# Kernel tuning notes

Hardware: AMD Instinct MI355X
Metric: run time of the kernel (lower is better)

Reference implementation:

```python
"""One layer of a hybrid autoregressive decoder trunk.

Layer (sandwich RMSNorm around every sub-layer, macaron half-step FFNs):
  x = x + 1/2 * PostNorm(SwiGLU_1(PreNorm(x)))
  x = x +       PostNorm(Mixer(PreNorm(x)))
  x = x + 1/2 * PostNorm(SwiGLU_2(PreNorm(x)))
Mixer = parallel head groups (Hymba style) behind ONE combined input projection:
  columns [0:512)     -> multi-scale causal pooling mixer (PoolFormer style), 4 channel groups,
                         trailing windows 2/4/8/16 via cumulative sums, minus the token,
                         per-group linear map, per-channel scale
  columns [512:1280)  -> sliding-window (128) GQA with per-head attention sinks (gpt-oss style),
                         8 query heads / 2 kv heads, head_dim 64, partial rotary (first 16 dims,
                         theta 500000), computed in banded 128-query blocks
  each group output is RMS-normalised, concatenated (1024 wide) and mapped by ONE output projection.
Inputs: x (BATCH, SEQ, D_MODEL) float32, positions (BATCH, SEQ) int32, per-layer weights stacked on a
leading DEPTH axis. Output: (BATCH, SEQ, D_MODEL).
"""
import jax, jax.numpy as jnp
from jax import lax

D_MODEL = 1024
BATCH = 4
SEQ = 8192
DEPTH = 1

POOL_WINDOWS = (2, 4, 8, 16)
POOL_WIDTH = D_MODEL // 2
POOL_GROUP = POOL_WIDTH // len(POOL_WINDOWS)
HEAD_DIM = 64
N_HEADS = (D_MODEL // 2) // HEAD_DIM
N_KV_HEADS = 2
ATTN_WIDTH = N_HEADS * HEAD_DIM
KV_WIDTH = N_KV_HEADS * HEAD_DIM
WINDOW = 128
BLOCK = 128
ROPE_THETA = 500000.0
ROT_DIM = HEAD_DIM // 4
MIX_WIDTH = POOL_WIDTH + ATTN_WIDTH
IN_WIDTH = POOL_WIDTH + ATTN_WIDTH + 2 * KV_WIDTH
D_FF = 2816
EPS = 1e-6
NEG_INF = -1e30


def rms_norm(x, g):
    xf = x.astype(jnp.float32)
    y = xf * lax.rsqrt(jnp.mean(xf * xf, axis=-1, keepdims=True) + EPS)
    return (y * g.astype(jnp.float32)).astype(x.dtype)


def swiglu(h, w_gu, w_down):
    gate, up = jnp.split(h @ w_gu, 2, axis=-1)
    return (jax.nn.silu(gate) * up) @ w_down


def pool_mix(u, w_pool, pool_scale):
    B, S, C = u.shape
    uf = u.astype(jnp.float32)
    cs = jnp.concatenate([jnp.zeros((B, 1, C), jnp.float32), jnp.cumsum(uf, axis=1)], axis=1)
    t = jnp.arange(S)
    outs = []
    for g, w in enumerate(POOL_WINDOWS):
        lo, hi = g * POOL_GROUP, (g + 1) * POOL_GROUP
        start = jnp.maximum(t + 1 - w, 0)
        cnt = (t + 1 - start).astype(jnp.float32)
        csg = cs[:, :, lo:hi]
        mean = (csg[:, 1:] - csg[:, start]) / cnt[None, :, None]
        outs.append(mean - uf[:, :, lo:hi])
    d = jnp.stack(outs, axis=2).astype(u.dtype)
    y = jnp.einsum('bsgc,gcd->bsgd', d, w_pool).reshape(B, S, POOL_WIDTH)
    return y * pool_scale


def apply_partial_rope(x, cos, sin):
    half = ROT_DIM // 2
    x1, x2 = x[..., :half], x[..., half:ROT_DIM]
    rot = jnp.concatenate([x1 * cos - x2 * sin, x2 * cos + x1 * sin], axis=-1)
    return jnp.concatenate([rot, x[..., ROT_DIM:]], axis=-1)


def swa_with_sinks(q, k, v, sinks):
    B, S = q.shape[0], q.shape[1]
    nb = S // BLOCK
    G = N_HEADS // N_KV_HEADS
    qb = q.reshape(B, nb, BLOCK, N_KV_HEADS, G, HEAD_DIM)
    pad = ((0, 0), (BLOCK, 0), (0, 0), (0, 0))
    kp = jnp.pad(k, pad).reshape(B, nb + 1, BLOCK, N_KV_HEADS, HEAD_DIM)
    vp = jnp.pad(v, pad).reshape(B, nb + 1, BLOCK, N_KV_HEADS, HEAD_DIM)
    kb = jnp.concatenate([kp[:, :-1], kp[:, 1:]], axis=2)
    vb = jnp.concatenate([vp[:, :-1], vp[:, 1:]], axis=2)
    s = jnp.einsum('bnqkgd,bnjkd->bnkgqj', qb, kb,
                   preferred_element_type=jnp.float32) * (HEAD_DIM ** -0.5)
    qi = jnp.arange(BLOCK)[:, None]
    kj = jnp.arange(2 * BLOCK)[None, :]
    diff = qi + BLOCK - kj
    band = (diff >= 0) & (diff < WINDOW)
    key_abs = jnp.arange(nb)[:, None] * BLOCK - BLOCK + kj
    valid = band[None] & (key_abs >= 0)[:, None, :]
    s = jnp.where(valid[None, :, None, None], s, NEG_INF)
    sink = jnp.broadcast_to(sinks.astype(jnp.float32).reshape(1, 1, N_KV_HEADS, G, 1, 1),
                            s.shape[:-1] + (1,))
    p = jax.nn.softmax(jnp.concatenate([s, sink], axis=-1), axis=-1)[..., :-1]
    o = jnp.einsum('bnkgqj,bnjkd->bnqkgd', p.astype(v.dtype), vb)
    return o.reshape(B, S, ATTN_WIDTH)


def token_mixer(h, cos, sin, w_in, w_pool, pool_scale, sinks, g_pool, g_attn, w_out):
    B, S, _ = h.shape
    z = h @ w_in
    u = z[..., :POOL_WIDTH]
    q = z[..., POOL_WIDTH:MIX_WIDTH].reshape(B, S, N_HEADS, HEAD_DIM)
    k = z[..., MIX_WIDTH:MIX_WIDTH + KV_WIDTH].reshape(B, S, N_KV_HEADS, HEAD_DIM)
    v = z[..., MIX_WIDTH + KV_WIDTH:].reshape(B, S, N_KV_HEADS, HEAD_DIM)
    pool_out = pool_mix(u, w_pool, pool_scale)
    q = apply_partial_rope(q, cos, sin)
    k = apply_partial_rope(k, cos, sin)
    attn_out = swa_with_sinks(q, k, v, sinks)
    y = jnp.concatenate([rms_norm(pool_out, g_pool), rms_norm(attn_out, g_attn)], axis=-1)
    return y @ w_out


def setup_inputs(seed: int = 0) -> dict:
    key = jax.random.key(seed)
    ks = jax.random.split(key, 24)
    f32 = jnp.float32

    def w(k, shape, fan_in):
        return jax.random.normal(k, shape, f32) * fan_in ** -0.5

    def gain(k, n):
        return 1.0 + 0.05 * jax.random.normal(k, (DEPTH, n), f32)

    x = jax.random.normal(ks[0], (BATCH, SEQ, D_MODEL), f32)
    offset = jax.random.randint(ks[1], (BATCH, 1), 0, 4096, jnp.int32)
    positions = offset + jnp.arange(SEQ, dtype=jnp.int32)[None, :]
    return {
        "x": x,
        "positions": positions,
        "ffn1_pre": gain(ks[2], D_MODEL),
        "ffn1_w_gu": w(ks[3], (DEPTH, D_MODEL, 2 * D_FF), D_MODEL),
        "ffn1_w_down": w(ks[4], (DEPTH, D_FF, D_MODEL), D_FF),
        "ffn1_post": gain(ks[5], D_MODEL),
        "mix_pre": gain(ks[6], D_MODEL),
        "w_in": w(ks[7], (DEPTH, D_MODEL, IN_WIDTH), D_MODEL),
        "w_pool": w(ks[8], (DEPTH, len(POOL_WINDOWS), POOL_GROUP, POOL_GROUP), POOL_GROUP),
        "pool_scale": 0.5 + 0.05 * jax.random.normal(ks[9], (DEPTH, POOL_WIDTH), f32),
        "sinks": 0.5 * jax.random.normal(ks[10], (DEPTH, N_HEADS), f32),
        "g_pool": gain(ks[11], POOL_WIDTH),
        "g_attn": gain(ks[12], ATTN_WIDTH),
        "w_out": w(ks[13], (DEPTH, MIX_WIDTH, D_MODEL), MIX_WIDTH),
        "mix_post": gain(ks[14], D_MODEL),
        "ffn2_pre": gain(ks[15], D_MODEL),
        "ffn2_w_gu": w(ks[16], (DEPTH, D_MODEL, 2 * D_FF), D_MODEL),
        "ffn2_w_down": w(ks[17], (DEPTH, D_FF, D_MODEL), D_FF),
        "ffn2_post": gain(ks[18], D_MODEL),
    }


def reference(x, positions, ffn1_pre, ffn1_w_gu, ffn1_w_down, ffn1_post,
              mix_pre, w_in, w_pool, pool_scale, sinks, g_pool, g_attn, w_out, mix_post,
              ffn2_pre, ffn2_w_gu, ffn2_w_down, ffn2_post):
    inv_freq = ROPE_THETA ** (-jnp.arange(0, ROT_DIM, 2, dtype=jnp.float32) / ROT_DIM)
    ang = positions.astype(jnp.float32)[..., None] * inv_freq
    cos = jnp.cos(ang)[:, :, None, :].astype(x.dtype)
    sin = jnp.sin(ang)[:, :, None, :].astype(x.dtype)
    for l in range(DEPTH):
        h = swiglu(rms_norm(x, ffn1_pre[l]), ffn1_w_gu[l], ffn1_w_down[l])
        x = x + 0.5 * rms_norm(h, ffn1_post[l])
        h = token_mixer(rms_norm(x, mix_pre[l]), cos, sin, w_in[l], w_pool[l], pool_scale[l],
                        sinks[l], g_pool[l], g_attn[l], w_out[l])
        x = x + rms_norm(h, mix_post[l])
        h = swiglu(rms_norm(x, ffn2_pre[l]), ffn2_w_gu[l], ffn2_w_down[l])
        x = x + 0.5 * rms_norm(h, ffn2_post[l])
    return x
```

## Files before the change

### kernel.hip

```cpp
#include <hip/hip_runtime.h>
#include <hip/hip_cooperative_groups.h>
#include <cstdio>
#include <cstdint>
namespace cg = cooperative_groups;
namespace pg8 {
#define PG8_LAS __attribute__((address_space(3)))
typedef unsigned short bf16_t;
typedef short bf16x8 __attribute__((ext_vector_type(8)));
typedef float f32x4 __attribute__((ext_vector_type(4)));
typedef unsigned u32x4 __attribute__((ext_vector_type(4)));
constexpr int BM = 256, BK = 64, HALF = 128, HTB = HALF * BK * 2  , STAGE_BYTES = 8 * HTB, NXCD = 8, WGM = 8;

__host__ __device__ __forceinline__ int lds_byte(int r, int c) { const int st = (r >> 4) * 2 + (c >> 5), rr = r & 15, cc = c & 31, ob = rr * 64 + cc * 2; return st * 1024 + (ob ^ (((ob >> 9) & 1) << 5)); }
__host__ __device__ __forceinline__ void stage_rc(int b, int& R, int& C) { const int st = b / 1024, sb = b % 1024, swz = sb ^ (((sb >> 9) & 1) << 5); R = (st >> 1) * 16 + swz / 64; C = (st & 1) * 32 + (swz % 64) / 2; }
__host__ __device__ __forceinline__ int perm32(int rho) { const int n = rho >> 4, i = rho & 15; return 8 * (i >> 2) + 4 * n + (i & 3); }

struct Unit { int pm, pn; };
struct Gemm { const bf16_t* A; const bf16_t* Bt; int M, N, K; };

struct StaticOrder {
    int nM, nN, nwg, G, c;
    __host__ __device__ void init(int M, int N, int G_, int c_) { nM = M / BM; nN = N / BM; nwg = nM * nN; G = G_; c = c_; }
    __host__ __device__ bool next(int i, Unit& u) const {
        const long L = (long)i * G + c; if (L >= nwg) return false;
// ... 46 lines not shown
__device__ __forceinline__ float silu_mul(float g, float u) { const float e = __builtin_amdgcn_exp2f(-1.4426950408889634f * g); return g * __builtin_amdgcn_rcpf(1.0f + e) * u; }

struct EpiSwiGLU {
    static constexpr bool PERM = true, AFTER_DRAIN = false;
    bf16_t* O; int ldc;
    __device__ __forceinline__ void operator()(const f32x4 (&acc)[2][2][4][2], const Unit& u, int wr, int wc, int fr, int fq) const {
        const int row0 = u.pm * BM + wr * 64 + fr, col0 = u.pn * HALF + wc * 32 + 8 * fq;
#pragma unroll
        for (int ai = 0; ai < 2; ++ai)
#pragma unroll
            for (int m = 0; m < 4; ++m) { bf16_t* rowp = O + (size_t)(row0 + ai * HALF + m * 16) * ldc + col0;
                const f32x4 g0 = acc[ai][0][m][0], g1 = acc[ai][0][m][1], u0 = acc[ai][1][m][0], u1 = acc[ai][1][m][1];
                u32x4 w; w.x = cvtpk(silu_mul(g0[0], u0[0]), silu_mul(g0[1], u0[1])); w.y = cvtpk(silu_mul(g0[2], u0[2]), silu_mul(g0[3], u0[3]));
                w.z = cvtpk(silu_mul(g1[0], u1[0]), silu_mul(g1[1], u1[1])); w.w = cvtpk(silu_mul(g1[2], u1[2]), silu_mul(g1[3], u1[3]));
                *(u32x4*)rowp = w; }
    }
};
struct EpiZ {
    static constexpr bool PERM = true, AFTER_DRAIN = false;
    bf16_t* Z; bf16_t* Vt; const float* cs; float qscale; int seq;
    __device__ __forceinline__ void operator()(const f32x4 (&acc)[2][2][4][2], const Unit& u, int wr, int wc, int fr, int fq) const {
        const int row0 = u.pm * BM + wr * 64 + fr, cl = wc * 32 + 8 * fq;
#pragma unroll
        for (int bj = 0; bj < 2; ++bj) {
            const int colh = u.pn * BM + bj * HALF;
            const bool isV = (colh == 1152);
            const bool rope = (colh >= 512) && (colh < 1152) && ((wc & 1) == 0) && (fq < 2);
            const float sc = (colh >= 512 && colh < 1024) ? qscale : 1.0f;
#pragma unroll
            for (int ai = 0; ai < 2; ++ai)
// ... 130 lines not shown
#undef PG8_LDB
#undef PG8_MMA
#undef PG8_WAIT_V
#undef PG8_WAIT_L
#undef PG8_BAR
#undef PG8_SCHED
}
}
constexpr int BATCH = 4, SEQ = 8192, D = 1024, M = BATCH * SEQ, FF = 2816, NGU = 2 * FF, NIN = 1280, NBLK = M / 128, NB_SEQ = SEQ / 128;
constexpr float EPS = 1e-6f;
constexpr float QSCALE = 0.125f * 1.4426950408889634f;
constexpr float LOG2E = 1.4426950408889634f;
constexpr int NWAVES = 8, NTHREADS = 512;
constexpr size_t MiB = 1u << 20;
constexpr size_t WS_WGU1 = 0, WS_WGU2 = 11 * MiB, WS_WD1 = 22 * MiB, WS_WD2 = 28 * MiB, WS_WIN = 34 * MiB, WS_WOUT = 37 * MiB, WS_WPOOL = 39 * MiB, WS_CS = 40 * MiB;
constexpr size_t WS_CTL = 46 * MiB, CTL_BYTES = 16384;
constexpr size_t WS_A = 48 * MiB, WS_HD = 112 * MiB, WS_H = 176 * MiB, WS_Z = 176 * MiB, WS_VT = 256 * MiB, WS_Y = 264 * MiB, WS_XR = 352 * MiB, WS_END = 416 * MiB;
static_assert((size_t)NGU * D * 2 <= 11 * MiB && (size_t)D * FF * 2 <= 6 * MiB && (size_t)NIN * D * 2 <= 3 * MiB && (size_t)M * 16 * 4 <= 8 * MiB, "ws map");
static_assert(WS_Z + (size_t)M * NIN * 2 <= WS_VT && WS_VT + (size_t)M * 128 * 2 <= WS_Y && WS_Y + (size_t)M * D * 2 <= WS_END && WS_H + (size_t)M * FF * 2 <= WS_XR && WS_XR + (size_t)M * D * 2 <= WS_END, "ws map 2");
constexpr int LDS_BYTES = 147456;
constexpr int KL_OFF = 0, KL_PITCH = 144, VL_OFF = 36864, VL_PITCH = 520, DL_OFF = 36864 + 33280, DL_PITCH = 272, SS_OFF = DL_OFF + 34816;
constexpr int UL_OFF = 0, UL_PITCH = 272, UL_ROWS = 143;
static_assert(UL_OFF + UL_ROWS * UL_PITCH <= DL_OFF, "U tile overlays K|V only");
static_assert(SS_OFF + 16 * 128 * 4 <= 131072, "mixer LDS");
constexpr int RS_OFF = SS_OFF + 16 * 128 * 4, STG_OFF = RS_OFF + 1024;
constexpr int MISC_OFF = STG_OFF + 32768;
static_assert(MISC_OFF >= 131072 && MISC_OFF + 128 <= LDS_BYTES && STG_OFF % 16 == 0, "LDS map");

#define LAS __attribute__((address_space(3)))
typedef unsigned short bf16;
typedef unsigned u32x4 __attribute__((ext_vector_type(4)));
typedef unsigned u32x2 __attribute__((ext_vector_type(2)));
typedef float f32x4 __attribute__((ext_vector_type(4)));
typedef float f32x16 __attribute__((ext_vector_type(16)));
typedef short bf16x8 __attribute__((ext_vector_type(8)));
using pg8::cvtpk;
__device__ __forceinline__ float bflo(unsigned w) { return __uint_as_float(w << 16); }
__device__ __forceinline__ float bfhi(unsigned w) { return __uint_as_float(w & 0xffff0000u); }
__device__ __forceinline__ float wave_sum(float v) {
#pragma unroll
    for (int o = 1; o < 64; o <<= 1) v += __shfl_xor(v, o);
    return v;
// ... 143 lines not shown
            asm volatile("s_waitcnt vmcnt(0)" ::: "memory");
        } else {
            XB_SPIN(xb_ld(&bar[XB_XGEN(b.x)]) == gen, bar);
            __builtin_amdgcn_fence(__ATOMIC_ACQUIRE, "agent");
            asm volatile("s_waitcnt vmcnt(0)" ::: "memory");
        }
    }
    __syncthreads();
}
#define MFMA32(a, b, c) __builtin_amdgcn_mfma_f32_32x32x16_bf16((a), (b), (c), 0, 0, 0)
__device__ __forceinline__ void load8(const bf16* p, float (&f)[8]) { const u32x4 w = *(const u32x4*)p;
    f[0] = bflo(w.x); f[1] = bfhi(w.x); f[2] = bflo(w.y); f[3] = bfhi(w.y); f[4] = bflo(w.z); f[5] = bfhi(w.z); f[6] = bflo(w.w); f[7] = bfhi(w.w); }

#define OPAQUE_V(x) asm volatile("" : "+v"(x))
#define OPAQUE_S(x) asm volatile("" : "+s"(x))
struct MixCtx { LAS unsigned char* lds; const bf16* Z; const bf16* Vt; const bf16* WpT; const float* pool_scale; const float* sinks; bf16* Y; size_t rowbase; int b, n, tid, lane, r32, hi, rg, ch; };

__device__ __forceinline__ void pool_load(const MixCtx& c, int g, u32x4 (&pre)[5]) {
#pragma unroll
    for (int k = 0; k < 5; ++k) { const int i = c.tid + NTHREADS * k, jr = i >> 4, cc = i & 15; pre[k] = (u32x4){0u, 0u, 0u, 0u};
        if (jr < UL_ROWS && c.n * 128 + jr - 15 >= 0) pre[k] = *(const u32x4*)(c.Z + (ptrdiff_t)((ptrdiff_t)c.rowbase + jr - 15) * NIN + g * 128 + cc * 8); }
}
template <int G> __device__ __forceinline__ void pool_group(const MixCtx& c, u32x4 (&pre)[5], unsigned (&kp)[16]) {
    constexpr int w = 2 << G;
    LAS unsigned char* lds = c.lds; int tid = c.tid, lane_ = c.lane, wid_ = c.rg + 4 * c.ch; OPAQUE_V(tid); OPAQUE_V(lane_); OPAQUE_S(wid_);
    const int r32 = lane_ & 31, hi = lane_ >> 5, rg = wid_ & 3, ch = wid_ >> 2;
#pragma unroll
    for (int k = 0; k < 5; ++k) { const int i = tid + NTHREADS * k, jr = i >> 4, cc = i & 15; if (jr < UL_ROWS) *(LAS u32x4*)(lds + UL_OFF + jr * UL_PITCH + cc * 16) = pre[k]; }
    __syncthreads();
    if (G < 3) pool_load(c, G + 1, pre);
    {
        const int c8 = tid & 15, t0 = (tid >> 4) * 4;
        const LAS unsigned char* ub = lds + UL_OFF + (15 + t0) * UL_PITCH + c8 * 16;
        float s[8], uv[8];
#pragma unroll
        for (int i = 0; i < 8; ++i) s[i] = 0.f;
#define LDU(row) do { const u32x4 w_ = *(const LAS u32x4*)(ub + (row) * UL_PITCH); uv[0] = bflo(w_.x); uv[1] = bfhi(w_.x); uv[2] = bflo(w_.y); uv[3] = bfhi(w_.y); uv[4] = bflo(w_.z); uv[5] = bfhi(w_.z); uv[6] = bflo(w_.w); uv[7] = bfhi(w_.w); } while (0)
#pragma unroll
        for (int j = 1 - w; j < 0; ++j) { LDU(j);
#pragma unroll
            for (int i = 0; i < 8; ++i) s[i] += uv[i]; }
#pragma unroll
        for (int tt = 0; tt < 4; ++tt) { const int t = t0 + tt;
            LDU(tt);
#pragma unroll
            for (int i = 0; i < 8; ++i) s[i] += uv[i];
            const int sp = c.n * 128 + t; const int cnt = (sp + 1 < w) ? sp + 1 : w; const float inv = 1.0f / (float)cnt;
            u32x4 o; o.x = cvtpk(s[0] * inv - uv[0], s[1] * inv - uv[1]); o.y = cvtpk(s[2] * inv - uv[2], s[3] * inv - uv[3]);
            o.z = cvtpk(s[4] * inv - uv[4], s[5] * inv - uv[5]); o.w = cvtpk(s[6] * inv - uv[6], s[7] * inv - uv[7]);
            *(LAS u32x4*)(lds + DL_OFF + t * DL_PITCH + c8 * 16) = o;
            LDU(tt - w + 1);
#pragma unroll
            for (int i = 0; i < 8; ++i) s[i] -= uv[i]; }
#undef LDU
    }
    __syncthreads();
    {
        f32x16 a0, a1;
#pragma unroll
        for (int i = 0; i < 16; ++i) { a0[i] = 0.f; a1[i] = 0.f; }
        const bf16* wp = c.WpT + (size_t)G * 16384 + (size_t)(64 * ch + r32) * 128 + 8 * hi;
#pragma unroll
        for (int ks = 0; ks < 8; ++ks) {
            const bf16x8 A = *(const LAS bf16x8*)(lds + DL_OFF + (32 * rg + r32) * DL_PITCH + (16 * ks + 8 * hi) * 2);
            const bf16x8 B0 = *(const bf16x8*)(wp + 16 * ks), B1 = *(const bf16x8*)(wp + 32 * 128 + 16 * ks);
            a0 = MFMA32(A, B0, a0); a1 = MFMA32(A, B1, a1);
        }
        const int c0 = G * 128 + 64 * ch + r32;
        const float ps0 = c.pool_scale[c0], ps1 = c.pool_scale[c0 + 32];
        LAS float* ssb = (LAS float*)(lds + SS_OFF) + (G * 2 + ch) * 128 + 32 * rg + 4 * hi;
#pragma unroll
        for (int r = 0; r < 16; ++r) { const int ro = (r & 3) + 8 * (r >> 2); const float v0 = a0[r] * ps0, v1 = a1[r] * ps1;
            const float q = half_sum32(v0 * v0 + v1 * v1);
            if (r32 == 0) ssb[ro] = q;
            kp[r] = cvtpk(v0, v1); }
    }
}
template <int KH, int GI> __device__ __forceinline__ void att_item(const MixCtx& c, bf16x8 (&qr)[4], const bf16* qp, unsigned (&kp)[16]) {
    LAS unsigned char* lds = c.lds; int lane_ = c.lane, wid_ = c.rg + 4 * c.ch; OPAQUE_V(lane_); OPAQUE_S(wid_);
    const int r32 = lane_ & 31, hi = lane_ >> 5, rg = wid_ & 3, ch = wid_ >> 2, n = c.n;
    const int h = KH * 4 + 2 * ch + GI;
    f32x16 S[5];
#pragma unroll
    for (int t = 0; t < 5; ++t) {
#pragma unroll
        for (int i = 0; i < 16; ++i) S[t][i] = 0.f;
#pragma unroll
        for (int d0 = 0; d0 < 4; ++d0) { const bf16x8 kf = *(const LAS bf16x8*)(lds + KL_OFF + (32 * (rg + t) + r32) * KL_PITCH + (16 * d0 + 8 * hi) * 2);
            S[t] = MFMA32(kf, qr[d0], S[t]); }
        if (t & 1) __builtin_amdgcn_sched_barrier(0);
    }
    if (GI == 0) {
#pragma unroll
        for (int d0 = 0; d0 < 4; ++d0) qr[d0] = *(const bf16x8*)(qp + 64 + 16 * d0);
    }
    const float sinkl = c.sinks[h] * LOG2E;
    float mx = sinkl;
#pragma unroll
    for (int t = 0; t < 5; ++t)
#pragma unroll
        for (int r = 0; r < 16; ++r) {
            const bool tv = (n > 0) || (rg + t >= 4);
            const bool valid = (t == 0) ? (tv && (crow(r, hi) > r32)) : (t == 4) ? (crow(r, hi) <= r32) : tv;
            const float sv = valid ? S[t][r] : -1e30f; S[t][r] = sv; mx = fmaxf(mx, sv); }
    mx = fmaxf(mx, __shfl_xor(mx, 32));
    float sum = 0.f;
#pragma unroll
    for (int t = 0; t < 5; ++t)
#pragma unroll
        for (int r = 0; r < 16; ++r) { const float p = __builtin_amdgcn_exp2f(S[t][r] - mx); S[t][r] = p; sum += p; }
    sum += __shfl_xor(sum, 32);
// ... 4 lines not shown
    for (int i = 0; i < 16; ++i) { o0[i] = 0.f; o1[i] = 0.f; }
#pragma unroll
    for (int t = 0; t < 5; ++t)
#pragma unroll
        for (int s = 0; s < 2; ++s) {
            u32x4 pw; pw.x = cvtpk(S[t][8 * s + 0], S[t][8 * s + 1]); pw.y = cvtpk(S[t][8 * s + 2], S[t][8 * s + 3]); pw.z = cvtpk(S[t][8 * s + 4], S[t][8 * s + 5]); pw.w = cvtpk(S[t][8 * s + 6], S[t][8 * s + 7]);
            const bf16x8 pa = __builtin_bit_cast(bf16x8, pw);
            const int keyb = 32 * (rg + t) + 16 * s + 4 * hi;
            const LAS unsigned char* vb = lds + VL_OFF + r32 * VL_PITCH + keyb * 2;
            const u32x2 l0 = *(const LAS u32x2*)(vb), h0 = *(const LAS u32x2*)(vb + 16);
            const u32x2 l1 = *(const LAS u32x2*)(vb + 32 * VL_PITCH), h1 = *(const LAS u32x2*)(vb + 32 * VL_PITCH + 16);
            const bf16x8 v0 = __builtin_bit_cast(bf16x8, ((u32x4){l0.x, l0.y, h0.x, h0.y})), v1 = __builtin_bit_cast(bf16x8, ((u32x4){l1.x, l1.y, h1.x, h1.y}));
            o0 = MFMA32(pa, v0, o0); o1 = MFMA32(pa, v1, o1);
            if (s == 1) __builtin_amdgcn_sched_barrier(0);
        }
    LAS float* ssb = (LAS float*)(lds + SS_OFF) + (8 + h) * 128 + 32 * rg + 4 * hi;
#pragma unroll
    for (int r = 0; r < 16; ++r) { const int ro = (r & 3) + 8 * (r >> 2); const float li = __shfl(linv, ro + 4 * hi);
        const float v0 = o0[r] * li, v1 = o1[r] * li;
        const float q = half_sum32(v0 * v0 + v1 * v1);
        if (r32 == 0) ssb[ro] = q;
        kp[r] = cvtpk(v0, v1); }
}
template <int KH> __device__ __forceinline__ void att_kvhead(const MixCtx& c, unsigned (&kpA)[16], unsigned (&kpB)[16]) {
    LAS unsigned char* lds = c.lds; int tid = c.tid; OPAQUE_V(tid); const int n = c.n;
    const bf16* qp = c.Z + (c.rowbase + 32 * c.rg + c.r32) * NIN + 512 + (KH * 4 + 2 * c.ch) * 64 + 8 * c.hi;
    bf16x8 qr[4];
#pragma unroll
    for (int d0 = 0; d0 < 4; ++d0) qr[d0] = *(const bf16x8*)(qp + 16 * d0);
#pragma unroll
    for (int k = 0; k < 4; ++k) {
        const int i = tid + NTHREADS * k, key = i >> 3, cc = i & 7; const bool valid = (n > 0) || (key >= 128);
        u32x4 v = (u32x4){0u, 0u, 0u, 0u};
        if (valid) v = *(const u32x4*)(c.Z + (c.rowbase + key - 128) * NIN + 1024 + KH * 64 + cc * 8);
        *(LAS u32x4*)(lds + KL_OFF + key * KL_PITCH + cc * 16) = v;
    }
#pragma unroll
    for (int k = 0; k < 4; ++k) {
        const int i = tid + NTHREADS * k, d = i >> 5, cc = i & 31; const bool valid = (n > 0) || (cc >= 16);
        u32x4 v = (u32x4){0u, 0u, 0u, 0u};
        if (valid) v = *(const u32x4*)(c.Vt + ((size_t)((c.b * 2 + KH) * 64 + d)) * SEQ + n * 128 - 128 + cc * 8);
        LAS u32x2* dst = (LAS u32x2*)(lds + VL_OFF + d * VL_PITCH + cc * 16);
        dst[0] = (u32x2){v.x, v.y}; dst[1] = (u32x2){v.z, v.w};
    }
    __syncthreads();
    att_item<KH, 0>(c, qr, qp, kpA);
    att_item<KH, 1>(c, qr, qp, kpB);
    __syncthreads();
}
__device__ __forceinline__ void finalize_item(const MixCtx& c, const unsigned (&kp)[16], const float* gptr, int colbase, int wid) {
    LAS bf16* stg = (LAS bf16*)(c.lds + STG_OFF) + wid * 2048; const LAS float* RS = (const LAS float*)(c.lds + RS_OFF);
    int lane = c.lane; OPAQUE_V(lane); const int r32 = lane & 31, hi = lane >> 5, rg = c.rg;
    const float g0 = gptr[r32], g1 = gptr[32 + r32];
#pragma unroll
    for (int r = 0; r < 16; ++r) { const int ro = (r & 3) + 8 * (r >> 2) + 4 * hi; const float rs = RS[32 * rg + ro];
        stg[ro * 64 + r32] = (bf16)(cvtpk(bflo(kp[r]) * rs * g0, 0.f) & 0xffffu); stg[ro * 64 + 32 + r32] = (bf16)(cvtpk(bfhi(kp[r]) * rs * g1, 0.f) & 0xffffu); }
    asm volatile("s_waitcnt lgkmcnt(0)" ::: "memory");
    bf16* yb = c.Y + (c.rowbase + 32 * rg + (lane >> 3)) * D + colbase + (lane & 7) * 8; asm volatile("" : "+v"(yb));
#pragma unroll
    for (int i = 0; i < 4; ++i) { const u32x4 v = *(const LAS u32x4*)(stg + (i * 8 + (lane >> 3)) * 64 + (lane & 7) * 8); *(u32x4*)(yb + (size_t)i * 8 * D) = v; }
    asm volatile("s_waitcnt lgkmcnt(0)" ::: "memory");
}
__device__ __forceinline__ void row_scale_table(LAS unsigned char* lds, int tid, int slot0) {
    if (tid < 128) { const LAS float* SS = (const LAS float*)(lds + SS_OFF); float ss = 0.f;
#pragma unroll
        for (int k = 0; k < 8; ++k) ss += SS[(slot0 + k) * 128 + tid];
        ((LAS float*)(lds + RS_OFF))[tid] = 1.0f / sqrtf(ss * (1.0f / 512.0f) + EPS); }
}
__device__ __forceinline__ void mixer_block(LAS unsigned char* lds, int blk, const bf16* Z, const bf16* Vt, const bf16* WpT, const float* pool_scale, const float* sinks,
                                            const float* g_pool, const float* g_attn, bf16* Y, int tid, int wid, int lane) {
    OPAQUE_V(tid); OPAQUE_V(lane); OPAQUE_S(wid);
    MixCtx c; c.lds = lds; c.Z = Z; c.Vt = Vt; c.WpT = WpT; c.pool_scale = pool_scale; c.sinks = sinks; c.Y = Y; c.rowbase = (size_t)blk * 128;
    c.b = blk / NB_SEQ; c.n = blk % NB_SEQ; c.tid = tid; c.lane = lane; c.r32 = lane & 31; c.hi = lane >> 5; c.rg = wid & 3; c.ch = wid >> 2;
    unsigned k0[16], k1[16], k2[16], k3[16];
    {
        u32x4 pre[5];
        pool_load(c, 0, pre);
        pool_group<0>(c, pre, k0); pool_group<1>(c, pre, k1); pool_group<2>(c, pre, k2); pool_group<3>(c, pre, k3);
    }
    __syncthreads();
    row_scale_table(lds, tid, 0);
    __syncthreads();
    { const int cb = 64 * c.ch;
      finalize_item(c, k0, g_pool + cb, cb, wid); finalize_item(c, k1, g_pool + 128 + cb, 128 + cb, wid); finalize_item(c, k2, g_pool + 256 + cb, 256 + cb, wid); finalize_item(c, k3, g_pool + 384 + cb, 384 + cb, wid); }
    att_kvhead<0>(c, k0, k1);
    att_kvhead<1>(c, k2, k3);
    row_scale_table(lds, tid, 8);
    __syncthreads();
    { const int h0 = 2 * c.ch;
      finalize_item(c, k0, g_attn + h0 * 64, 512 + h0 * 64, wid); finalize_item(c, k1, g_attn + (h0 + 1) * 64, 512 + (h0 + 1) * 64, wid);
      finalize_item(c, k2, g_attn + (h0 + 4) * 64, 512 + (h0 + 4) * 64, wid); finalize_item(c, k3, g_attn + (h0 + 5) * 64, 512 + (h0 + 5) * 64, wid); }
    __syncthreads();
}
__global__ void __launch_bounds__(NTHREADS, 2) hybrid_fwd(Args args) {
    extern __shared__ __attribute__((aligned(16))) unsigned char lds_raw[];
    LAS unsigned char* lds = (LAS unsigned char*)lds_raw;
    cg::grid_group grid = cg::this_grid();
    const int tid = threadIdx.x, lane = tid & 63, wid = __builtin_amdgcn_readfirstlane(tid >> 6);
    const int G = gridDim.x, bx = blockIdx.x;
    const int vcu = (G % 8 == 0) ? (bx % 8) * (G / 8) + bx / 8 : bx;
    const int gw = vcu * NWAVES + wid, NGW = G * NWAVES;
    unsigned char* ws = args.ws;
    bf16 *Wgu1 = (bf16*)(ws + WS_WGU1), *Wgu2 = (bf16*)(ws + WS_WGU2), *Wd1 = (bf16*)(ws + WS_WD1), *Wd2 = (bf16*)(ws + WS_WD2), *Win = (bf16*)(ws + WS_WIN), *Wout = (bf16*)(ws + WS_WOUT), *WpT = (bf16*)(ws + WS_WPOOL);
    float* CS = (float*)(ws + WS_CS);
    bf16 *A = (bf16*)(ws + WS_A), *HD = (bf16*)(ws + WS_HD), *H = (bf16*)(ws + WS_H), *Z = (bf16*)(ws + WS_Z), *Vt = (bf16*)(ws + WS_VT), *Y = (bf16*)(ws + WS_Y), *XR = (bf16*)(ws + WS_XR);
    const int lo = args.ph_lo, hi = args.ph_hi;
#define IN(k) (lo <= (k) && (k) < hi)
#define SEAM(k) do { if (IN(k) && IN((k) + 1)) { if ((k) == 0) grid.sync(); else xcd_barrier(bar); } } while (0)
    if (tid < 32) ((LAS unsigned*)(lds + MISC_OFF))[tid] = 0u;
    __syncthreads();
    XcdBarrier bar; bar.bar = (unsigned*)(ws + WS_CTL); bar.x = 0; bar.st = nullptr;
    if (hi - lo > 1) bar = xcd_barrier_post((unsigned*)(ws + WS_CTL), (volatile LAS unsigned*)(lds + MISC_OFF) + 8);

    if (IN(0)) {
        LAS float* scr = (LAS float*)(lds + wid * 16384);
        constexpr int I_GU = (D / 64) * (NGU / 32), I_DN = (FF / 64) * (D / 32), I_IN = (D / 64) * (NIN / 32), I_OUT = (D / 64) * (D / 32), I_PL = 4 * 2 * 4;
        constexpr int NITEMS = 2 * I_GU + 2 * I_DN + I_IN + I_OUT + I_PL;
        for (int it = gw; it < NITEMS; it += NGW) {
            int r = it;
            if (r < I_GU) { transpose_item(args.ffn1_wgu, D, NGU, Wgu1, 1, scr, r, lane); continue; } r -= I_GU;
// ... 16 lines not shown
        pg8::gemm_phase<pg8::EpiSwiGLU, pg8::StaticOrder, true, true>(lds, g, S, E);
    }
    SEAM(1);
    if (IN(2)) {
        pg8::Gemm g{H, Wd1, M, D, FF}; pg8::StaticOrder S; S.init(M, D, G, bx); pg8::EpiBf16<0> E{HD, D, nullptr, 0, 0, 1.f};
        pg8::gemm_phase<pg8::EpiBf16<0>, pg8::StaticOrder, true, true>(lds, g, S, E);
    }
    SEAM(2);
    if (IN(3)) thin_rows<true, false, true>(args.x, XR, HD, args.ffn1_post, args.mix_pre, A, 0.5f, gw, NGW, lane);
    SEAM(3);
    if (IN(4)) {
        pg8::Gemm g{A, Win, M, NIN, D}; pg8::StaticOrder S; S.init(M, NIN, G, bx); pg8::EpiZ E{Z, Vt, CS, QSCALE, SEQ};
        pg8::gemm_phase<pg8::EpiZ, pg8::StaticOrder, true, true>(lds, g, S, E);
    }
    SEAM(4);
    if (IN(5)) { for (int blk = vcu; blk < NBLK; blk += G) mixer_block(lds, blk, Z, Vt, WpT, args.pool_scale, args.sinks, args.g_pool, args.g_attn, Y, tid, wid, lane); }
    SEAM(5);
    if (IN(6)) {
        pg8::Gemm g{Y, Wout, M, D, D}; pg8::StaticOrder S; S.init(M, D, G, bx); pg8::EpiBf16<0> E{HD, D, nullptr, 0, 0, 1.f};
        pg8::gemm_phase<pg8::EpiBf16<0>, pg8::StaticOrder, true, true>(lds, g, S, E);
    }
    SEAM(6);
    if (IN(7)) thin_rows<true, true, true>(XR, XR, HD, args.mix_post, args.ffn2_pre, A, 1.0f, gw, NGW, lane);
    SEAM(7);
    if (IN(8)) {
        pg8::Gemm g{A, Wgu2, M, NGU, D}; pg8::StaticOrder S; S.init(M, NGU, G, bx); pg8::EpiSwiGLU E{H, FF};
        pg8::gemm_phase<pg8::EpiSwiGLU, pg8::StaticOrder, true, true>(lds, g, S, E);
    }
    SEAM(8);
    if (IN(9)) {
        pg8::Gemm g{H, Wd2, M, D, FF}; pg8::StaticOrder S; S.init(M, D, G, bx); pg8::EpiBf16<0> E{HD, D, nullptr, 0, 0, 1.f};
        pg8::gemm_phase<pg8::EpiBf16<0>, pg8::StaticOrder, true, true>(lds, g, S, E);
    }
    SEAM(9);
    if (IN(10)) thin_rows<false, true, false>(XR, args.out, HD, args.ffn2_post, nullptr, nullptr, 0.5f, gw, NGW, lane);
// ... 39 lines not shown
```

Measured before the change: 1.416 ms.

## Run pooling and attention mixer halves concurrently, fold attention RMS scale into out-proj

Splits the mixer block's eight waves into two halves. Four waves run all pooling groups while the other four run all attention heads, instead of every wave doing both in sequence. The attention-group RMS factor is no longer applied inside the mixer: it is saved per row and applied in a new row-scale epilogue of the output projection, and the pooling outputs are pre-divided by it so the result stays the same. Barrier counts are hand-matched between the two halves. LDS use grows to 160 KiB, and the change adds a global per-row scale buffer and extra divisions in exchange for more overlap and fewer serial passes.

New measurement: 1.399 ms. No clear change (-1.2%).

```diff
diff --git a/kernel.hip b/kernel.hip
--- a/kernel.hip
+++ b/kernel.hip
@@ -84,6 +84,21 @@
                 u32x4 w; w.x = cvtpk(silu_mul(g0[0], u0[0]), silu_mul(g0[1], u0[1])); w.y = cvtpk(silu_mul(g0[2], u0[2]), silu_mul(g0[3], u0[3]));
                 w.z = cvtpk(silu_mul(g1[0], u1[0]), silu_mul(g1[1], u1[1])); w.w = cvtpk(silu_mul(g1[2], u1[2]), silu_mul(g1[3], u1[3]));
                 *(u32x4*)rowp = w; }
+    }
+};
+struct EpiRowScale {
+    static constexpr bool PERM = true, AFTER_DRAIN = false;
+    bf16_t* O; int ldc; const float* rs;
+    __device__ __forceinline__ void operator()(const f32x4 (&acc)[2][2][4][2], const Unit& u, int wr, int wc, int fr, int fq) const {
+        const int row0 = u.pm * BM + wr * 64 + fr, col0 = u.pn * BM + wc * 32 + 8 * fq;
+#pragma unroll
+        for (int ai = 0; ai < 2; ++ai)
+#pragma unroll
+            for (int m = 0; m < 4; ++m) { const int row = row0 + ai * HALF + m * 16; const float sc = rs[row]; bf16_t* rowp = O + (size_t)row * ldc + col0;
+#pragma unroll
+                for (int bj = 0; bj < 2; ++bj) { const f32x4 v0 = acc[ai][bj][m][0] * sc, v1 = acc[ai][bj][m][1] * sc;
+                    u32x4 w; w.x = cvtpk(v0[0], v0[1]); w.y = cvtpk(v0[2], v0[3]); w.z = cvtpk(v1[0], v1[1]); w.w = cvtpk(v1[2], v1[3]);
+                    *(u32x4*)(rowp + bj * HALF) = w; } }
     }
 };
 struct EpiZ {
@@ -244,18 +259,14 @@
 constexpr int NWAVES = 8, NTHREADS = 512;
 constexpr size_t MiB = 1u << 20;
 constexpr size_t WS_WGU1 = 0, WS_WGU2 = 11 * MiB, WS_WD1 = 22 * MiB, WS_WD2 = 28 * MiB, WS_WIN = 34 * MiB, WS_WOUT = 37 * MiB, WS_WPOOL = 39 * MiB, WS_CS = 40 * MiB;
-constexpr size_t WS_CTL = 46 * MiB, CTL_BYTES = 16384;
+constexpr size_t WS_CTL = 46 * MiB, CTL_BYTES = 16384, WS_RA = 47 * MiB;
 constexpr size_t WS_A = 48 * MiB, WS_HD = 112 * MiB, WS_H = 176 * MiB, WS_Z = 176 * MiB, WS_VT = 256 * MiB, WS_Y = 264 * MiB, WS_XR = 352 * MiB, WS_END = 416 * MiB;
 static_assert((size_t)NGU * D * 2 <= 11 * MiB && (size_t)D * FF * 2 <= 6 * MiB && (size_t)NIN * D * 2 <= 3 * MiB && (size_t)M * 16 * 4 <= 8 * MiB, "ws map");
 static_assert(WS_Z + (size_t)M * NIN * 2 <= WS_VT && WS_VT + (size_t)M * 128 * 2 <= WS_Y && WS_Y + (size_t)M * D * 2 <= WS_END && WS_H + (size_t)M * FF * 2 <= WS_XR && WS_XR + (size_t)M * D * 2 <= WS_END, "ws map 2");
-constexpr int LDS_BYTES = 147456;
-constexpr int KL_OFF = 0, KL_PITCH = 144, VL_OFF = 36864, VL_PITCH = 520, DL_OFF = 36864 + 33280, DL_PITCH = 272, SS_OFF = DL_OFF + 34816;
-constexpr int UL_OFF = 0, UL_PITCH = 272, UL_ROWS = 143;
-static_assert(UL_OFF + UL_ROWS * UL_PITCH <= DL_OFF, "U tile overlays K|V only");
-static_assert(SS_OFF + 16 * 128 * 4 <= 131072, "mixer LDS");
-constexpr int RS_OFF = SS_OFF + 16 * 128 * 4, STG_OFF = RS_OFF + 1024;
-constexpr int MISC_OFF = STG_OFF + 32768;
-static_assert(MISC_OFF >= 131072 && MISC_OFF + 128 <= LDS_BYTES && STG_OFF % 16 == 0, "LDS map");
+constexpr int LDS_BYTES = 163840;
+constexpr int KL_OFF = 0, KL_PITCH = 144, VL_OFF = 36864, VL_PITCH = 520, UL_OFF = 70144, UL_PITCH = 272, UL_ROWS = 143, DL_OFF = UL_OFF + 38912, DL_PITCH = 272;
+constexpr int RAL_OFF = DL_OFF + 34816, ASTG_OFF = RAL_OFF + 512, MISC_OFF = ASTG_OFF + 16384;
+static_assert(UL_ROWS * UL_PITCH <= 38912 && MISC_OFF >= 131072 && MISC_OFF + 128 <= LDS_BYTES && ASTG_OFF % 16 == 0 && DL_OFF % 16 == 0, "LDS map");
 
 #define LAS __attribute__((address_space(3)))
 typedef unsigned short bf16;
@@ -429,23 +440,20 @@
 
 #define OPAQUE_V(x) asm volatile("" : "+v"(x))
 #define OPAQUE_S(x) asm volatile("" : "+s"(x))
-struct MixCtx { LAS unsigned char* lds; const bf16* Z; const bf16* Vt; const bf16* WpT; const float* pool_scale; const float* sinks; bf16* Y; size_t rowbase; int b, n, tid, lane, r32, hi, rg, ch; };
-
-__device__ __forceinline__ void pool_load(const MixCtx& c, int g, u32x4 (&pre)[5]) {
-#pragma unroll
-    for (int k = 0; k < 5; ++k) { const int i = c.tid + NTHREADS * k, jr = i >> 4, cc = i & 15; pre[k] = (u32x4){0u, 0u, 0u, 0u};
-        if (jr < UL_ROWS && c.n * 128 + jr - 15 >= 0) pre[k] = *(const u32x4*)(c.Z + (ptrdiff_t)((ptrdiff_t)c.rowbase + jr - 15) * NIN + g * 128 + cc * 8); }
-}
-template <int G> __device__ __forceinline__ void pool_group(const MixCtx& c, u32x4 (&pre)[5], unsigned (&kp)[16]) {
+struct MixCtx { LAS unsigned char* lds; const bf16* Z; const bf16* Vt; const bf16* WpT; const float* pool_scale; const float* sinks; const float* g_pool; const float* g_attn; bf16* Y; float* RA; size_t rowbase; int b, n, htid, lane, hw; };
+
+template <int G> __device__ __forceinline__ void pool_group(const MixCtx& c, f32x16& ssacc, unsigned (&kA)[16], unsigned (&kB)[16]) {
     constexpr int w = 2 << G;
-    LAS unsigned char* lds = c.lds; int tid = c.tid, lane_ = c.lane, wid_ = c.rg + 4 * c.ch; OPAQUE_V(tid); OPAQUE_V(lane_); OPAQUE_S(wid_);
-    const int r32 = lane_ & 31, hi = lane_ >> 5, rg = wid_ & 3, ch = wid_ >> 2;
-#pragma unroll
-    for (int k = 0; k < 5; ++k) { const int i = tid + NTHREADS * k, jr = i >> 4, cc = i & 15; if (jr < UL_ROWS) *(LAS u32x4*)(lds + UL_OFF + jr * UL_PITCH + cc * 16) = pre[k]; }
+    LAS unsigned char* lds = c.lds; int htid = c.htid, lane_ = c.lane, hw = c.hw; OPAQUE_V(htid); OPAQUE_V(lane_); OPAQUE_S(hw);
+    const int r32 = lane_ & 31, hi = lane_ >> 5;
+#pragma unroll
+    for (int k = 0; k < 9; ++k) { const int i = htid + 256 * k, jr = i >> 4, cc = i & 15;
+        if (jr < UL_ROWS) { u32x4 v = (u32x4){0u, 0u, 0u, 0u};
+            if (c.n * 128 + jr - 15 >= 0) v = *(const u32x4*)(c.Z + (ptrdiff_t)((ptrdiff_t)c.rowbase + jr - 15) * NIN + G * 128 + cc * 8);
+            *(LAS u32x4*)(lds + UL_OFF + jr * UL_PITCH + cc * 16) = v; } }
     __syncthreads();
-    if (G < 3) pool_load(c, G + 1, pre);
     {
-        const int c8 = tid & 15, t0 = (tid >> 4) * 4;
+        const int c8 = htid & 15, t0 = (htid >> 4) * 8;
         const LAS unsigned char* ub = lds + UL_OFF + (15 + t0) * UL_PITCH + c8 * 16;
         float s[8], uv[8];
 #pragma unroll
@@ -456,7 +464,7 @@
 #pragma unroll
             for (int i = 0; i < 8; ++i) s[i] += uv[i]; }
 #pragma unroll
-        for (int tt = 0; tt < 4; ++tt) { const int t = t0 + tt;
+        for (int tt = 0; tt < 8; ++tt) { const int t = t0 + tt;
             LDU(tt);
 #pragma unroll
             for (int i = 0; i < 8; ++i) s[i] += uv[i];
@@ -470,31 +478,65 @@
 #undef LDU
     }
     __syncthreads();
-    {
+#pragma unroll
+    for (int j2 = 0; j2 < 2; ++j2) {
         f32x16 a0, a1;
 #pragma unroll
         for (int i = 0; i < 16; ++i) { a0[i] = 0.f; a1[i] = 0.f; }
-        const bf16* wp = c.WpT + (size_t)G * 16384 + (size_t)(64 * ch + r32) * 128 + 8 * hi;
+        const bf16* wp = c.WpT + (size_t)G * 16384 + (size_t)(64 * j2 + r32) * 128 + 8 * hi;
 #pragma unroll
         for (int ks = 0; ks < 8; ++ks) {
-            const bf16x8 A = *(const LAS bf16x8*)(lds + DL_OFF + (32 * rg + r32) * DL_PITCH + (16 * ks + 8 * hi) * 2);
+            const bf16x8 A = *(const LAS bf16x8*)(lds + DL_OFF + (32 * hw + r32) * DL_PITCH + (16 * ks + 8 * hi) * 2);
             const bf16x8 B0 = *(const bf16x8*)(wp + 16 * ks), B1 = *(const bf16x8*)(wp + 32 * 128 + 16 * ks);
             a0 = MFMA32(A, B0, a0); a1 = MFMA32(A, B1, a1);
         }
-        const int c0 = G * 128 + 64 * ch + r32;
-        const float ps0 = c.pool_scale[c0], ps1 = c.pool_scale[c0 + 32];
-        LAS float* ssb = (LAS float*)(lds + SS_OFF) + (G * 2 + ch) * 128 + 32 * rg + 4 * hi;
-#pragma unroll
-        for (int r = 0; r < 16; ++r) { const int ro = (r & 3) + 8 * (r >> 2); const float v0 = a0[r] * ps0, v1 = a1[r] * ps1;
-            const float q = half_sum32(v0 * v0 + v1 * v1);
-            if (r32 == 0) ssb[ro] = q;
-            kp[r] = cvtpk(v0, v1); }
-    }
-}
-template <int KH, int GI> __device__ __forceinline__ void att_item(const MixCtx& c, bf16x8 (&qr)[4], const bf16* qp, unsigned (&kp)[16]) {
-    LAS unsigned char* lds = c.lds; int lane_ = c.lane, wid_ = c.rg + 4 * c.ch; OPAQUE_V(lane_); OPAQUE_S(wid_);
-    const int r32 = lane_ & 31, hi = lane_ >> 5, rg = wid_ & 3, ch = wid_ >> 2, n = c.n;
-    const int h = KH * 4 + 2 * ch + GI;
+        const float* psp = c.pool_scale + G * 128 + 64 * j2 + r32;
+        const float ps0 = psp[0], ps1 = psp[32];
+#pragma unroll
+        for (int r = 0; r < 16; ++r) { const float v0 = a0[r] * ps0, v1 = a1[r] * ps1;
+            { float q_ = ssacc[r] + (v0 * v0 + v1 * v1); asm volatile("" : "+v"(q_)); ssacc[r] = q_; }
+            unsigned pk_ = cvtpk(v0, v1); asm volatile("" : "+v"(pk_));
+            if (j2 == 0) kA[r] = pk_; else kB[r] = pk_; }
+        __builtin_amdgcn_sched_barrier(0);
+    }
+    __syncthreads();
+}
+__device__ __forceinline__ void store_item(const MixCtx& c, LAS bf16* stg, const unsigned (&kp)[16], const float (&f)[16], const float* gptr, int colbase) {
+    int lane = c.lane; OPAQUE_V(lane); const int r32 = lane & 31, hi = lane >> 5;
+    const float g0 = gptr[r32], g1 = gptr[32 + r32];
+#pragma unroll
+    for (int r = 0; r < 16; ++r) { const int ro = (r & 3) + 8 * (r >> 2) + 4 * hi;
+        stg[ro * 64 + r32] = (bf16)(cvtpk(bflo(kp[r]) * f[r] * g0, 0.f) & 0xffffu); stg[ro * 64 + 32 + r32] = (bf16)(cvtpk(bfhi(kp[r]) * f[r] * g1, 0.f) & 0xffffu); }
+    asm volatile("s_waitcnt lgkmcnt(0)" ::: "memory");
+    size_t yo = (c.rowbase + 32 * c.hw + (lane >> 3)) * D + colbase + (lane & 7) * 8; OPAQUE_V(yo); bf16* yb = c.Y + yo;
+#pragma unroll
+    for (int i = 0; i < 4; ++i) { const u32x4 v = *(const LAS u32x4*)(stg + (i * 8 + (lane >> 3)) * 64 + (lane & 7) * 8); *(u32x4*)(yb + (size_t)i * 8 * D) = v; }
+    asm volatile("s_waitcnt lgkmcnt(0)" ::: "memory");
+}
+__device__ __forceinline__ void pool_half(const MixCtx& c) {
+    f32x16 ssacc;
+#pragma unroll
+    for (int r = 0; r < 16; ++r) ssacc[r] = 0.f;
+    unsigned a0[16], b0[16], a1[16], b1[16], a2[16], b2[16], a3[16], b3[16];
+    pool_group<0>(c, ssacc, a0, b0); pool_group<1>(c, ssacc, a1, b1); pool_group<2>(c, ssacc, a2, b2); pool_group<3>(c, ssacc, a3, b3);
+    int lane = c.lane; OPAQUE_V(lane); const int hi = lane >> 5;
+    const LAS float* RAL = (const LAS float*)(c.lds + RAL_OFF);
+    float f[16];
+#pragma unroll
+    for (int r = 0; r < 16; ++r) { const int ro = (r & 3) + 8 * (r >> 2) + 4 * hi; const float ss = half_sum32(ssacc[r]);
+        f[r] = __builtin_amdgcn_rsqf(ss * (1.0f / 512.0f) + EPS) * __builtin_amdgcn_rcpf(RAL[32 * c.hw + ro]); }
+    if (c.htid < 128) c.RA[c.rowbase + c.htid] = RAL[c.htid];
+    LAS bf16* stg = (LAS bf16*)(c.lds + UL_OFF) + c.hw * 2048;
+    store_item(c, stg, a0, f, c.g_pool, 0); store_item(c, stg, b0, f, c.g_pool + 64, 64);
+    store_item(c, stg, a1, f, c.g_pool + 128, 128); store_item(c, stg, b1, f, c.g_pool + 192, 192);
+    store_item(c, stg, a2, f, c.g_pool + 256, 256); store_item(c, stg, b2, f, c.g_pool + 320, 320);
+    store_item(c, stg, a3, f, c.g_pool + 384, 384); store_item(c, stg, b3, f, c.g_pool + 448, 448);
+    __syncthreads();
+}
+template <int KH, int GI> __device__ __forceinline__ void att_item(const MixCtx& c, bf16x8 (&qr)[4], const bf16* qp, f32x16& ssacc) {
+    LAS unsigned char* lds = c.lds; int lane_ = c.lane, rg = c.hw; OPAQUE_V(lane_); OPAQUE_S(rg);
+    const int r32 = lane_ & 31, hi = lane_ >> 5, n = c.n;
+    constexpr int h = KH * 4 + GI;
     f32x16 S[5];
 #pragma unroll
     for (int t = 0; t < 5; ++t) {
@@ -505,11 +547,12 @@
             S[t] = MFMA32(kf, qr[d0], S[t]); }
         if (t & 1) __builtin_amdgcn_sched_barrier(0);
     }
-    if (GI == 0) {
-#pragma unroll
-        for (int d0 = 0; d0 < 4; ++d0) qr[d0] = *(const bf16x8*)(qp + 64 + 16 * d0);
+    if (GI < 3) {
+#pragma unroll
+        for (int d0 = 0; d0 < 4; ++d0) qr[d0] = *(const bf16x8*)(qp + 64 * (GI + 1) + 16 * d0);
     }
     const float sinkl = c.sinks[h] * LOG2E;
+    const float g0 = c.g_attn[h * 64 + r32], g1 = c.g_attn[h * 64 + 32 + r32];
     float mx = sinkl;
 #pragma unroll
     for (int t = 0; t < 5; ++t)
@@ -544,83 +587,63 @@
             o0 = MFMA32(pa, v0, o0); o1 = MFMA32(pa, v1, o1);
             if (s == 1) __builtin_amdgcn_sched_barrier(0);
         }
-    LAS float* ssb = (LAS float*)(lds + SS_OFF) + (8 + h) * 128 + 32 * rg + 4 * hi;
-#pragma unroll
-    for (int r = 0; r < 16; ++r) { const int ro = (r & 3) + 8 * (r >> 2); const float li = __shfl(linv, ro + 4 * hi);
+    LAS bf16* stg = (LAS bf16*)(lds + ASTG_OFF) + rg * 2048;
+#pragma unroll
+    for (int r = 0; r < 16; ++r) { const int ro = (r & 3) + 8 * (r >> 2) + 4 * hi; const float li = __shfl(linv, ro);
         const float v0 = o0[r] * li, v1 = o1[r] * li;
-        const float q = half_sum32(v0 * v0 + v1 * v1);
-        if (r32 == 0) ssb[ro] = q;
-        kp[r] = cvtpk(v0, v1); }
-}
-template <int KH> __device__ __forceinline__ void att_kvhead(const MixCtx& c, unsigned (&kpA)[16], unsigned (&kpB)[16]) {
-    LAS unsigned char* lds = c.lds; int tid = c.tid; OPAQUE_V(tid); const int n = c.n;
-    const bf16* qp = c.Z + (c.rowbase + 32 * c.rg + c.r32) * NIN + 512 + (KH * 4 + 2 * c.ch) * 64 + 8 * c.hi;
+        { float q_ = ssacc[r] + (v0 * v0 + v1 * v1); asm volatile("" : "+v"(q_)); ssacc[r] = q_; }
+        stg[ro * 64 + r32] = (bf16)(cvtpk(v0 * g0, 0.f) & 0xffffu); stg[ro * 64 + 32 + r32] = (bf16)(cvtpk(v1 * g1, 0.f) & 0xffffu); }
+    asm volatile("s_waitcnt lgkmcnt(0)" ::: "memory");
+    size_t yo = (c.rowbase + 32 * rg + (lane_ >> 3)) * D + 512 + h * 64 + (lane_ & 7) * 8; OPAQUE_V(yo); bf16* yb = c.Y + yo;
+#pragma unroll
+    for (int i = 0; i < 4; ++i) { const u32x4 v = *(const LAS u32x4*)(stg + (i * 8 + (lane_ >> 3)) * 64 + (lane_ & 7) * 8); *(u32x4*)(yb + (size_t)i * 8 * D) = v; }
+    asm volatile("s_waitcnt lgkmcnt(0)" ::: "memory");
+}
+template <int KH> __device__ __forceinline__ void att_kvhead(const MixCtx& c, f32x16& ssacc) {
+    LAS unsigned char* lds = c.lds; int htid = c.htid; OPAQUE_V(htid); const int n = c.n;
+    const bf16* qp = c.Z + (c.rowbase + 32 * c.hw + (c.lane & 31)) * NIN + 512 + (KH * 4) * 64 + 8 * (c.lane >> 5);
     bf16x8 qr[4];
 #pragma unroll
     for (int d0 = 0; d0 < 4; ++d0) qr[d0] = *(const bf16x8*)(qp + 16 * d0);
 #pragma unroll
-    for (int k = 0; k < 4; ++k) {
-        const int i = tid + NTHREADS * k, key = i >> 3, cc = i & 7; const bool valid = (n > 0) || (key >= 128);
+    for (int k = 0; k < 8; ++k) {
+        const int i = htid + 256 * k, key = i >> 3, cc = i & 7; const bool valid = (n > 0) || (key >= 128);
         u32x4 v = (u32x4){0u, 0u, 0u, 0u};
         if (valid) v = *(const u32x4*)(c.Z + (c.rowbase + key - 128) * NIN + 1024 + KH * 64 + cc * 8);
         *(LAS u32x4*)(lds + KL_OFF + key * KL_PITCH + cc * 16) = v;
     }
 #pragma unroll
-    for (int k = 0; k < 4; ++k) {
-        const int i = tid + NTHREADS * k, d = i >> 5, cc = i & 31; const bool valid = (n > 0) || (cc >= 16);
+    for (int k = 0; k < 8; ++k) {
+        const int i = htid + 256 * k, d = i >> 5, cc = i & 31; const bool valid = (n > 0) || (cc >= 16);
         u32x4 v = (u32x4){0u, 0u, 0u, 0u};
         if (valid) v = *(const u32x4*)(c.Vt + ((size_t)((c.b * 2 + KH) * 64 + d)) * SEQ + n * 128 - 128 + cc * 8);
         LAS u32x2* dst = (LAS u32x2*)(lds + VL_OFF + d * VL_PITCH + cc * 16);
         dst[0] = (u32x2){v.x, v.y}; dst[1] = (u32x2){v.z, v.w};
     }
     __syncthreads();
-    att_item<KH, 0>(c, qr, qp, kpA);
-    att_item<KH, 1>(c, qr, qp, kpB);
-    __syncthreads();
-}
-__device__ __forceinline__ void finalize_item(const MixCtx& c, const unsigned (&kp)[16], const float* gptr, int colbase, int wid) {
-    LAS bf16* stg = (LAS bf16*)(c.lds + STG_OFF) + wid * 2048; const LAS float* RS = (const LAS float*)(c.lds + RS_OFF);
-    int lane = c.lane; OPAQUE_V(lane); const int r32 = lane & 31, hi = lane >> 5, rg = c.rg;
-    const float g0 = gptr[r32], g1 = gptr[32 + r32];
-#pragma unroll
-    for (int r = 0; r < 16; ++r) { const int ro = (r & 3) + 8 * (r >> 2) + 4 * hi; const float rs = RS[32 * rg + ro];
-        stg[ro * 64 + r32] = (bf16)(cvtpk(bflo(kp[r]) * rs * g0, 0.f) & 0xffffu); stg[ro * 64 + 32 + r32] = (bf16)(cvtpk(bfhi(kp[r]) * rs * g1, 0.f) & 0xffffu); }
-    asm volatile("s_waitcnt lgkmcnt(0)" ::: "memory");
-    bf16* yb = c.Y + (c.rowbase + 32 * rg + (lane >> 3)) * D + colbase + (lane & 7) * 8; asm volatile("" : "+v"(yb));
-#pragma unroll
-    for (int i = 0; i < 4; ++i) { const u32x4 v = *(const LAS u32x4*)(stg + (i * 8 + (lane >> 3)) * 64 + (lane & 7) * 8); *(u32x4*)(yb + (size_t)i * 8 * D) = v; }
-    asm volatile("s_waitcnt lgkmcnt(0)" ::: "memory");
-}
-__device__ __forceinline__ void row_scale_table(LAS unsigned char* lds, int tid, int slot0) {
-    if (tid < 128) { const LAS float* SS = (const LAS float*)(lds + SS_OFF); float ss = 0.f;
-#pragma unroll
-        for (int k = 0; k < 8; ++k) ss += SS[(slot0 + k) * 128 + tid];
-        ((LAS float*)(lds + RS_OFF))[tid] = 1.0f / sqrtf(ss * (1.0f / 512.0f) + EPS); }
+    att_item<KH, 0>(c, qr, qp, ssacc); __syncthreads();
+    att_item<KH, 1>(c, qr, qp, ssacc); __syncthreads();
+    att_item<KH, 2>(c, qr, qp, ssacc); __syncthreads();
+    att_item<KH, 3>(c, qr, qp, ssacc);
+}
+__device__ __forceinline__ void att_half(const MixCtx& c) {
+    f32x16 ssacc;
+#pragma unroll
+    for (int r = 0; r < 16; ++r) ssacc[r] = 0.f;
+    att_kvhead<0>(c, ssacc); __syncthreads();
+    att_kvhead<1>(c, ssacc);
+    { int lane = c.lane; OPAQUE_V(lane); const int r32 = lane & 31, hi = lane >> 5; LAS float* RAL = (LAS float*)(c.lds + RAL_OFF);
+#pragma unroll
+      for (int r = 0; r < 16; ++r) { const int ro = (r & 3) + 8 * (r >> 2) + 4 * hi; const float ss = half_sum32(ssacc[r]);
+          if (r32 == 0) RAL[32 * c.hw + ro] = __builtin_amdgcn_rsqf(ss * (1.0f / 512.0f) + EPS); } }
+    __syncthreads(); __syncthreads(); __syncthreads(); __syncthreads();
 }
 __device__ __forceinline__ void mixer_block(LAS unsigned char* lds, int blk, const bf16* Z, const bf16* Vt, const bf16* WpT, const float* pool_scale, const float* sinks,
-                                            const float* g_pool, const float* g_attn, bf16* Y, int tid, int wid, int lane) {
+                                            const float* g_pool, const float* g_attn, bf16* Y, float* RA, int tid, int wid, int lane) {
     OPAQUE_V(tid); OPAQUE_V(lane); OPAQUE_S(wid);
-    MixCtx c; c.lds = lds; c.Z = Z; c.Vt = Vt; c.WpT = WpT; c.pool_scale = pool_scale; c.sinks = sinks; c.Y = Y; c.rowbase = (size_t)blk * 128;
-    c.b = blk / NB_SEQ; c.n = blk % NB_SEQ; c.tid = tid; c.lane = lane; c.r32 = lane & 31; c.hi = lane >> 5; c.rg = wid & 3; c.ch = wid >> 2;
-    unsigned k0[16], k1[16], k2[16], k3[16];
-    {
-        u32x4 pre[5];
-        pool_load(c, 0, pre);
-        pool_group<0>(c, pre, k0); pool_group<1>(c, pre, k1); pool_group<2>(c, pre, k2); pool_group<3>(c, pre, k3);
-    }
-    __syncthreads();
-    row_scale_table(lds, tid, 0);
-    __syncthreads();
-    { const int cb = 64 * c.ch;
-      finalize_item(c, k0, g_pool + cb, cb, wid); finalize_item(c, k1, g_pool + 128 + cb, 128 + cb, wid); finalize_item(c, k2, g_pool + 256 + cb, 256 + cb, wid); finalize_item(c, k3, g_pool + 384 + cb, 384 + cb, wid); }
-    att_kvhead<0>(c, k0, k1);
-    att_kvhead<1>(c, k2, k3);
-    row_scale_table(lds, tid, 8);
-    __syncthreads();
-    { const int h0 = 2 * c.ch;
-      finalize_item(c, k0, g_attn + h0 * 64, 512 + h0 * 64, wid); finalize_item(c, k1, g_attn + (h0 + 1) * 64, 512 + (h0 + 1) * 64, wid);
-      finalize_item(c, k2, g_attn + (h0 + 4) * 64, 512 + (h0 + 4) * 64, wid); finalize_item(c, k3, g_attn + (h0 + 5) * 64, 512 + (h0 + 5) * 64, wid); }
-    __syncthreads();
+    MixCtx c; c.lds = lds; c.Z = Z; c.Vt = Vt; c.WpT = WpT; c.pool_scale = pool_scale; c.sinks = sinks; c.g_pool = g_pool; c.g_attn = g_attn; c.Y = Y; c.RA = RA; c.rowbase = (size_t)blk * 128;
+    c.b = blk / NB_SEQ; c.n = blk % NB_SEQ; c.htid = tid & 255; c.lane = lane; c.hw = wid & 3;
+    if (wid < 4) pool_half(c); else att_half(c);
 }
 __global__ void __launch_bounds__(NTHREADS, 2) hybrid_fwd(Args args) {
     extern __shared__ __attribute__((aligned(16))) unsigned char lds_raw[];
@@ -633,7 +656,7 @@
     unsigned char* ws = args.ws;
     bf16 *Wgu1 = (bf16*)(ws + WS_WGU1), *Wgu2 = (bf16*)(ws + WS_WGU2), *Wd1 = (bf16*)(ws + WS_WD1), *Wd2 = (bf16*)(ws + WS_WD2), *Win = (bf16*)(ws + WS_WIN), *Wout = (bf16*)(ws + WS_WOUT), *WpT = (bf16*)(ws + WS_WPOOL);
     float* CS = (float*)(ws + WS_CS);
-    bf16 *A = (bf16*)(ws + WS_A), *HD = (bf16*)(ws + WS_HD), *H = (bf16*)(ws + WS_H), *Z = (bf16*)(ws + WS_Z), *Vt = (bf16*)(ws + WS_VT), *Y = (bf16*)(ws + WS_Y), *XR = (bf16*)(ws + WS_XR);
+    bf16 *A = (bf16*)(ws + WS_A), *HD = (bf16*)(ws + WS_HD), *H = (bf16*)(ws + WS_H), *Z = (bf16*)(ws + WS_Z), *Vt = (bf16*)(ws + WS_VT), *Y = (bf16*)(ws + WS_Y), *XR = (bf16*)(ws + WS_XR); float* RAg = (float*)(ws + WS_RA);
     const int lo = args.ph_lo, hi = args.ph_hi;
 #define IN(k) (lo <= (k) && (k) < hi)
 #define SEAM(k) do { if (IN(k) && IN((k) + 1)) { if ((k) == 0) grid.sync(); else xcd_barrier(bar); } } while (0)
@@ -680,11 +703,11 @@
         pg8::gemm_phase<pg8::EpiZ, pg8::StaticOrder, true, true>(lds, g, S, E);
     }
     SEAM(4);
-    if (IN(5)) { for (int blk = vcu; blk < NBLK; blk += G) mixer_block(lds, blk, Z, Vt, WpT, args.pool_scale, args.sinks, args.g_pool, args.g_attn, Y, tid, wid, lane); }
+    if (IN(5)) { for (int blk = vcu; blk < NBLK; blk += G) mixer_block(lds, blk, Z, Vt, WpT, args.pool_scale, args.sinks, args.g_pool, args.g_attn, Y, RAg, tid, wid, lane); }
     SEAM(5);
     if (IN(6)) {
-        pg8::Gemm g{Y, Wout, M, D, D}; pg8::StaticOrder S; S.init(M, D, G, bx); pg8::EpiBf16<0> E{HD, D, nullptr, 0, 0, 1.f};
-        pg8::gemm_phase<pg8::EpiBf16<0>, pg8::StaticOrder, true, true>(lds, g, S, E);
+        pg8::Gemm g{Y, Wout, M, D, D}; pg8::StaticOrder S; S.init(M, D, G, bx); pg8::EpiRowScale E{HD, D, RAg};
+        pg8::gemm_phase<pg8::EpiRowScale, pg8::StaticOrder, true, true>(lds, g, S, E);
     }
     SEAM(6);
     if (IN(7)) thin_rows<true, true, true>(XR, XR, HD, args.mix_post, args.ffn2_pre, A, 1.0f, gw, NGW, lane);
```
